# Kernel tuning notes

Measured on AMD Instinct MI355X. Metric: run time of the kernel, lower is better.

## Reference

```python
"""Hybrid streaming-encoder block (1 layer): parallel RWKV-7 time mixing and chunked Gated DeltaNet
branches sharing one pre-norm and one combined input projection, merged Griffin-style by per-channel
sigmoid gates, one output projection, then a gated MLP with a causal depthwise conv, final RMSNorm.

Inputs:  x (BATCH, SEQ, D_MODEL) float32 plus per-layer parameters with a leading DEPTH axis.
Output:  (BATCH, SEQ, D_MODEL).
"""
import jax, jax.numpy as jnp
from jax import lax
import numpy as np

D_MODEL = 1024
BATCH = 8
SEQ = 4096
DEPTH = 1

CHUNK = 64
RWKV_HEADS = 8
RWKV_HEAD_DIM = 64
RWKV_WIDTH = RWKV_HEADS * RWKV_HEAD_DIM
DECAY_LORA = 64
ICLR_LORA = 64
GATE_LORA = 128
GDN_HEADS = 4
GDN_HEAD_DIM = 128
GDN_WIDTH = GDN_HEADS * GDN_HEAD_DIM
GDN_CONV = 4
FFN_HIDDEN = 2816
FFN_CONV = 3
NORM_EPS = 1e-6
L2_EPS = 1e-6
RWKV_GN_EPS = 64e-5

RWKV_SHIFT_WIDTH = 3 * RWKV_WIDTH + DECAY_LORA + ICLR_LORA + GATE_LORA
IN_SPLITS = (RWKV_SHIFT_WIDTH, 3 * GDN_WIDTH, GDN_WIDTH, GDN_HEADS, GDN_HEADS, D_MODEL, D_MODEL)
IN_WIDTH = RWKV_SHIFT_WIDTH + 4 * GDN_WIDTH + 2 * GDN_HEADS + 2 * D_MODEL


def _split(t, sizes):
    cuts = [int(c) for c in np.cumsum(sizes)[:-1]]
    return jnp.split(t, cuts, axis=-1)


def rms_norm(t, gain, eps=NORM_EPS):
    tf = t.astype(jnp.float32)
    y = tf * lax.rsqrt(jnp.mean(tf * tf, axis=-1, keepdims=True) + eps)
    return (y * gain.astype(jnp.float32)).astype(t.dtype)


def l2norm(t):
    tf = t.astype(jnp.float32)
    return (tf * lax.rsqrt(jnp.sum(tf * tf, axis=-1, keepdims=True) + L2_EPS)).astype(t.dtype)


def causal_depthwise_conv(t, w):
    width = w.shape[0]
    T = t.shape[1]
    tp = jnp.pad(t, ((0, 0), (width - 1, 0), (0, 0)))
    out = tp[:, 0:T] * w[0]
    for i in range(1, width):
        out = out + tp[:, i:i + T] * w[i]
    return out


def token_shift(t):
    return jnp.pad(t, ((0, 0), (1, 0), (0, 0)))[:, :-1]


def group_norm_heads(y, w, b):
    yf = y.astype(jnp.float32)
    mean = jnp.mean(yf, axis=-1, keepdims=True)
    var = jnp.mean(jnp.square(yf - mean), axis=-1, keepdims=True)
    yn = (yf - mean) * lax.rsqrt(var + RWKV_GN_EPS)
    H, D = y.shape[-2], y.shape[-1]
    return (yn * w.reshape(H, D) + b.reshape(H, D)).astype(y.dtype)


def wkv7_scan(r, w, k, v, a, b):
    dtype = r.dtype
    B, T, H, D = r.shape
    xs = tuple(jnp.moveaxis(t.astype(jnp.float32), 1, 0) for t in (r, w, k, v, a, b))

    def step(S, inp):
        r_t, w_t, k_t, v_t, a_t, b_t = inp
        sa = jnp.einsum('bhvk,bhk->bhv', S, a_t)
        S = S * w_t[:, :, None, :] + sa[..., None] * b_t[:, :, None, :] + v_t[..., None] * k_t[:, :, None, :]
        y = jnp.einsum('bhvk,bhk->bhv', S, r_t)
        return S, y

    S0 = jnp.zeros((B, H, D, D), jnp.float32)
    _, y = lax.scan(step, S0, xs)
    return jnp.moveaxis(y, 0, 1).astype(dtype)


def rwkv7_mix(p, mu, w0, w2, a0, a2, g2, k_k, k_a, r_k, ln_w, ln_b):
    B, T, _ = p.shape
    p = p + (token_shift(p) - p) * mu
    r, k, v, wl, al, gl = _split(p, (RWKV_WIDTH, RWKV_WIDTH, RWKV_WIDTH, DECAY_LORA, ICLR_LORA, GATE_LORA))
    w_log = -jax.nn.softplus(-(w0 + jnp.tanh(wl) @ w2)) - 0.5
    a = jax.nn.sigmoid(a0 + al @ a2)
    g = jax.nn.sigmoid(gl) @ g2

    def heads(t):
        return t.reshape(B, T, RWKV_HEADS, RWKV_HEAD_DIM)

    kk = l2norm(heads(k * k_k))
    k = k * (1 + (a - 1) * k_a)
    r_h, k_h, v_h, a_h = heads(r), heads(k), heads(v), heads(a)
    decay = jnp.exp(-jnp.exp(heads(w_log).astype(jnp.float32)))
    y = wkv7_scan(r_h, decay, k_h, v_h, -kk, kk * a_h)
    y = group_norm_heads(y, ln_w, ln_b)
    y = y + jnp.sum(r_h * k_h * r_k, axis=-1, keepdims=True) * v_h
    return y.reshape(B, T, RWKV_WIDTH) * g


def chunk_gated_delta_rule(q, k, v, g, beta):
    dtype = v.dtype
    B, T, H, Dk = q.shape
    Dv = v.shape[-1]
    N = T // CHUNK

    def to_chunks(t):
        t = t.astype(jnp.float32).reshape((B, N, CHUNK, H) + t.shape[3:])
        return jnp.moveaxis(t, 3, 1)

    q = to_chunks(q) * (Dk ** -0.5)
    k, v, g, beta = to_chunks(k), to_chunks(v), to_chunks(g), to_chunks(beta)
    gc = jnp.cumsum(g, axis=-1)
    causal = jnp.tril(jnp.ones((CHUNK, CHUNK), bool))
    strict = jnp.tril(jnp.ones((CHUNK, CHUNK), bool), -1)
    diff = gc[..., :, None] - gc[..., None, :]
    decay = jnp.where(causal, jnp.exp(jnp.where(causal, diff, 0.0)), 0.0)
    k_beta = k * beta[..., None]
    v_beta = v * beta[..., None]
    Lmat = jnp.where(strict, jnp.einsum('bhncd,bhnsd->bhncs', k_beta, k) * decay, 0.0)
    eye = jnp.eye(CHUNK, dtype=jnp.float32)
    Tinv = lax.linalg.triangular_solve(Lmat + eye, jnp.broadcast_to(eye, Lmat.shape),
                                       left_side=True, lower=True, unit_diagonal=True)
    u = jnp.einsum('bhncs,bhnsd->bhncd', Tinv, v_beta)
    wk = jnp.einsum('bhncs,bhnsd->bhncd', Tinv, k_beta * jnp.exp(gc)[..., None])
    attn = jnp.where(causal, jnp.einsum('bhncd,bhnsd->bhncs', q, k) * decay, 0.0)
    q_dec = q * jnp.exp(gc)[..., None]
    g_last = gc[..., -1]
    k_dec = k * jnp.exp(g_last[..., None] - gc)[..., None]
    xs = (jnp.moveaxis(q_dec, 2, 0), jnp.moveaxis(wk, 2, 0), jnp.moveaxis(u, 2, 0),
          jnp.moveaxis(attn, 2, 0), jnp.moveaxis(k_dec, 2, 0), jnp.moveaxis(g_last, 2, 0))

    def step(S, inp):
        q_n, w_n, u_n, attn_n, k_n, gl_n = inp
        v_new = u_n - jnp.einsum('bhcd,bhde->bhce', w_n, S)
        o = jnp.einsum('bhcd,bhde->bhce', q_n, S) + jnp.einsum('bhcs,bhse->bhce', attn_n, v_new)
        S = S * jnp.exp(gl_n)[..., None, None] + jnp.einsum('bhcd,bhce->bhde', k_n, v_new)
        return S, o

    S0 = jnp.zeros((B, H, Dk, Dv), jnp.float32)
    _, o = lax.scan(step, S0, xs)
    o = jnp.transpose(o, (1, 0, 3, 2, 4)).reshape(B, T, H, Dv)
    return o.astype(dtype)


def gated_deltanet_mix(qkv, z, a_raw, b_raw, conv_w, a_log, dt_bias, norm_w):
    B, T, _ = qkv.shape
    qkv = jax.nn.silu(causal_depthwise_conv(qkv, conv_w))
    q, k, v = _split(qkv, (GDN_WIDTH, GDN_WIDTH, GDN_WIDTH))
    q = l2norm(q.reshape(B, T, GDN_HEADS, GDN_HEAD_DIM))
    k = l2norm(k.reshape(B, T, GDN_HEADS, GDN_HEAD_DIM))
    v = v.reshape(B, T, GDN_HEADS, GDN_HEAD_DIM)
    beta = jax.nn.sigmoid(b_raw)
    g = -jnp.exp(a_log.astype(jnp.float32)) * jax.nn.softplus(a_raw.astype(jnp.float32) + dt_bias.astype(jnp.float32))
    o = chunk_gated_delta_rule(q, k, v, g, beta)
    o = rms_norm(o, norm_w) * jax.nn.silu(z.reshape(B, T, GDN_HEADS, GDN_HEAD_DIM))
    return o.reshape(B, T, GDN_WIDTH)


def setup_inputs(seed: int = 0) -> dict:
    key = jax.random.key(seed)
    ks = jax.random.split(key, 32)
    L = DEPTH

    def nrm(k, shape, scale):
        return jax.random.normal(k, shape, jnp.float32) * scale

    dt = jnp.exp(jax.random.uniform(ks[17], (L, GDN_HEADS), minval=float(np.log(1e-3)), maxval=float(np.log(1e-1))))
    return {
        'x': nrm(ks[0], (BATCH, SEQ, D_MODEL), 1.0),
        'norm1_g': 1.0 + nrm(ks[1], (L, D_MODEL), 0.02),
        'w_in': nrm(ks[2], (L, D_MODEL, IN_WIDTH), D_MODEL ** -0.5),
        'rwkv_mu': jax.random.uniform(ks[3], (L, RWKV_SHIFT_WIDTH)),
        'rwkv_w0': jax.random.uniform(ks[4], (L, RWKV_WIDTH), minval=-6.5, maxval=-1.0),
        'rwkv_w2': nrm(ks[5], (L, DECAY_LORA, RWKV_WIDTH), 0.5 * DECAY_LORA ** -0.5),
        'rwkv_a0': nrm(ks[6], (L, RWKV_WIDTH), 0.1),
        'rwkv_a2': nrm(ks[7], (L, ICLR_LORA, RWKV_WIDTH), 0.5 * ICLR_LORA ** -0.5),
        'rwkv_g2': nrm(ks[8], (L, GATE_LORA, RWKV_WIDTH), GATE_LORA ** -0.5),
        'rwkv_k_k': 0.85 + nrm(ks[9], (L, RWKV_WIDTH), 0.05),
        'rwkv_k_a': 1.0 + nrm(ks[10], (L, RWKV_WIDTH), 0.05),
        'rwkv_r_k': nrm(ks[11], (L, RWKV_HEADS, RWKV_HEAD_DIM), 0.1),
        'rwkv_ln_w': 1.0 + nrm(ks[12], (L, RWKV_WIDTH), 0.02),
        'rwkv_ln_b': nrm(ks[13], (L, RWKV_WIDTH), 0.02),
        'rwkv_proj': nrm(ks[14], (L, RWKV_WIDTH, D_MODEL), RWKV_WIDTH ** -0.5),
        'gdn_conv_w': nrm(ks[15], (L, GDN_CONV, 3 * GDN_WIDTH), GDN_CONV ** -0.5),
        'gdn_a_log': jnp.log(jax.random.uniform(ks[16], (L, GDN_HEADS), minval=1.0, maxval=16.0)),
        'gdn_dt_bias': dt + jnp.log(-jnp.expm1(-dt)),
        'gdn_norm_w': 1.0 + nrm(ks[18], (L, GDN_HEAD_DIM), 0.02),
        'gdn_proj': nrm(ks[19], (L, GDN_WIDTH, D_MODEL), GDN_WIDTH ** -0.5),
        'w_out': nrm(ks[20], (L, D_MODEL, D_MODEL), D_MODEL ** -0.5),
        'norm2_g': 1.0 + nrm(ks[21], (L, D_MODEL), 0.02),
        'ffn_up': nrm(ks[22], (L, D_MODEL, 2 * FFN_HIDDEN), D_MODEL ** -0.5),
        'ffn_conv_w': nrm(ks[23], (L, FFN_CONV, 2 * FFN_HIDDEN), FFN_CONV ** -0.5),
        'ffn_down': nrm(ks[24], (L, FFN_HIDDEN, D_MODEL), FFN_HIDDEN ** -0.5),
        'final_g': 1.0 + nrm(ks[25], (D_MODEL,), 0.02),
    }


def reference(x, norm1_g, w_in, rwkv_mu, rwkv_w0, rwkv_w2, rwkv_a0, rwkv_a2, rwkv_g2, rwkv_k_k,
              rwkv_k_a, rwkv_r_k, rwkv_ln_w, rwkv_ln_b, rwkv_proj, gdn_conv_w, gdn_a_log, gdn_dt_bias,
              gdn_norm_w, gdn_proj, w_out, norm2_g, ffn_up, ffn_conv_w, ffn_down, final_g):
    for l in range(DEPTH):
        u = rms_norm(x, norm1_g[l])
        p = u @ w_in[l]
        p_rwkv, qkv, z, a_raw, b_raw, gate_a, gate_b = _split(p, IN_SPLITS)
        y_a = rwkv7_mix(p_rwkv, rwkv_mu[l], rwkv_w0[l], rwkv_w2[l], rwkv_a0[l], rwkv_a2[l], rwkv_g2[l],
                        rwkv_k_k[l], rwkv_k_a[l], rwkv_r_k[l], rwkv_ln_w[l], rwkv_ln_b[l]) @ rwkv_proj[l]
        y_b = gated_deltanet_mix(qkv, z, a_raw, b_raw, gdn_conv_w[l], gdn_a_log[l], gdn_dt_bias[l],
                                 gdn_norm_w[l]) @ gdn_proj[l]
        mixed = jax.nn.sigmoid(gate_a) * y_a + jax.nn.sigmoid(gate_b) * y_b
        x = x + mixed @ w_out[l]
        h = rms_norm(x, norm2_g[l]) @ ffn_up[l]
        h = causal_depthwise_conv(h, ffn_conv_w[l])
        h_gate, h_up = _split(h, (FFN_HIDDEN, FFN_HIDDEN))
        x = x + (jax.nn.silu(h_gate) * h_up) @ ffn_down[l]
    return rms_norm(x, final_g)
```

## Files before the change

kernel.hip:

```cpp
#include <hip/hip_runtime.h>
#include <hip/hip_cooperative_groups.h>
#include <cstdio>
#include <cstdint>
namespace cg = cooperative_groups;
namespace pg8 {
#define PG8_LAS __attribute__((address_space(3)))
typedef unsigned short bf16_t;
typedef short bf16x8 __attribute__((ext_vector_type(8)));
typedef float f32x4 __attribute__((ext_vector_type(4)));
typedef unsigned u32x4 __attribute__((ext_vector_type(4)));
constexpr int BM = 256, BK = 64, HALF = 128, HTB = HALF * BK * 2  , STAGE_BYTES = 8 * HTB, NXCD = 8, WGM = 8;

__host__ __device__ __forceinline__ int lds_byte(int r, int c) { const int st = (r >> 4) * 2 + (c >> 5), rr = r & 15, cc = c & 31, ob = rr * 64 + cc * 2; return st * 1024 + (ob ^ (((ob >> 9) & 1) << 5)); }
__host__ __device__ __forceinline__ void stage_rc(int b, int& R, int& C) { const int st = b / 1024, sb = b % 1024, swz = sb ^ (((sb >> 9) & 1) << 5); R = (st >> 1) * 16 + swz / 64; C = (st & 1) * 32 + (swz % 64) / 2; }
__host__ __device__ __forceinline__ int perm32(int rho) { const int n = rho >> 4, i = rho & 15; return 8 * (i >> 2) + 4 * n + (i & 3); }

struct Unit { int pm, pn; };
struct Gemm { const bf16_t* A; const bf16_t* Bt; int M, N, K; };

struct StaticOrder {
    int nM, nN, nwg, G, c;
    __host__ __device__ void init(int M, int N, int G_, int c_) { nM = M / BM; nN = N / BM; nwg = nM * nN; G = G_; c = c_; }
    __host__ __device__ bool next(int i, Unit& u) const {
        const long L = (long)i * G + c; if (L >= nwg) return false;
// ... 134 lines not shown
typedef float f32x4 __attribute__((ext_vector_type(4)));
typedef float f32x2 __attribute__((ext_vector_type(2)));

constexpr int NWAVES = 8;
constexpr int M_TOK = 32768, TSEQ = 4096, DM = 1024;
constexpr int NP1 = 5888;
constexpr int FFH = 2816, FF2 = 5632;
constexpr size_t MiB = 1u << 20;
constexpr size_t WS_CTL = 0, CTL_ZERO_BYTES = 1 * MiB;
constexpr size_t CTL_RS2 = 256 * 1024, CTL_RS3 = 384 * 1024;
constexpr size_t WS_WIN = 1 * MiB, WS_WPROJ = 13 * MiB, WS_WOUT = 15 * MiB, WS_WLORA = 17 * MiB;
constexpr size_t WS_PG = 18 * MiB, WS_PZ = 146 * MiB, WS_PQ = 178 * MiB, WS_XN = 274 * MiB;
constexpr size_t WS_GV = 338 * MiB, WS_R = 370 * MiB, WS_K = 402 * MiB, WS_V = 434 * MiB, WS_KK = 466 * MiB;
constexpr size_t WS_ALPHA = 498 * MiB, WS_BETA = 499 * MiB;
constexpr size_t WS_BP = 178 * MiB, WS_G = 210 * MiB, WS_WUP = 242 * MiB, WS_WDN = 253 * MiB;
constexpr size_t WS_GQ = 274 * MiB, WS_GK = 306 * MiB;
constexpr size_t WS_YAB = 274 * MiB, WS_MIX = 370 * MiB, WS_X2B = 434 * MiB;
constexpr size_t WS_H = 18 * MiB, WS_ACT = 274 * MiB;
constexpr size_t WS_NEED = 512 * MiB;
constexpr size_t DO_PR = 0, DO_ALORA = 112 * MiB, DO_DEC = 0, DO_Y = 64 * MiB, DO_O = 96 * MiB;

constexpr int LDS_BYTES = 147456;
#ifndef PHMASK
#define PHMASK 0xFFFFu
#endif

__device__ __forceinline__ float bf_lo(unsigned u) { return __uint_as_float(u << 16); }
__device__ __forceinline__ float bf_hi(unsigned u) { return __uint_as_float(u & 0xffff0000u); }
__device__ __forceinline__ unsigned pk2(float lo, float hi) { return pg8::cvt_pk_bf16(lo, hi); }
__device__ __forceinline__ void unpack8(const u32x4 u, float (&f)[8]) {
    f[0] = bf_lo(u.x); f[1] = bf_hi(u.x); f[2] = bf_lo(u.y); f[3] = bf_hi(u.y); f[4] = bf_lo(u.z); f[5] = bf_hi(u.z); f[6] = bf_lo(u.w); f[7] = bf_hi(u.w);
}
__device__ __forceinline__ u32x4 pack8(const float (&f)[8]) { u32x4 o; o.x = pk2(f[0], f[1]); o.y = pk2(f[2], f[3]); o.z = pk2(f[4], f[5]); o.w = pk2(f[6], f[7]); return o; }
__device__ __forceinline__ float sigmoidf_(float x) { return 1.0f / (1.0f + __expf(-x)); }
__device__ __forceinline__ float siluf_(float x) { return x * sigmoidf_(x); }
#define LDS_WAIT() asm volatile("s_waitcnt lgkmcnt(0)" ::: "memory")
#define WG_BAR() do { asm volatile("s_waitcnt lgkmcnt(0)" ::: "memory"); __builtin_amdgcn_s_barrier(); asm volatile("" ::: "memory"); } while (0)

template <int CTRL> __device__ __forceinline__ float dppf(float x) {
    return __int_as_float(__builtin_amdgcn_update_dpp(0, __float_as_int(x), CTRL, 0xF, 0xF, true));
}
__device__ __forceinline__ float red16(float x) { x += dppf<0xB1>(x); x += dppf<0x4E>(x); x += dppf<0x141>(x); x += dppf<0x140>(x); return x; }
__device__ __forceinline__ float red8(float x) { x += dppf<0xB1>(x); x += dppf<0x4E>(x); x += dppf<0x141>(x); return x; }
__device__ __forceinline__ float wave_sum(float v) {
#pragma unroll
    for (int o = 1; o < 64; o <<= 1) v += __shfl_xor(v, o);
    return v;
}

__device__ __forceinline__ void tr_item(const float* __restrict__ W, int ldw, int src_col, int k0, bf16* __restrict__ WT, int ldk, int dst_row,
                                        const float* __restrict__ gain, LAS float* scr, int lane) {
#pragma unroll 8
    for (int i = 0; i < 32; ++i) { const int kk = 2 * i + (lane >> 5); float g = gain ? gain[k0 + kk] : 1.0f;
        scr[kk * 33 + (lane & 31)] = W[(size_t)(k0 + kk) * ldw + src_col + (lane & 31)] * g; }
    LDS_WAIT(); asm volatile("" ::: "memory");
    const int c = lane & 7;
#pragma unroll
    for (int j = 0; j < 4; ++j) { const int n = (lane >> 3) + 8 * j; const LAS float* s = scr + (8 * c) * 33 + n;
        u32x4 o; o.x = pk2(s[0 * 33], s[1 * 33]); o.y = pk2(s[2 * 33], s[3 * 33]); o.z = pk2(s[4 * 33], s[5 * 33]); o.w = pk2(s[6 * 33], s[7 * 33]);
        *(u32x4*)(WT + (size_t)(dst_row + n) * ldk + k0 + 8 * c) = o; }
    LDS_WAIT(); asm volatile("" ::: "memory");
}

struct EpiP1 {
    static constexpr bool PERM = true, AFTER_DRAIN = false;
    bf16 *PR, *PQ, *PZ, *PG;
    __device__ __forceinline__ void operator()(const pg8::f32x4 (&acc)[2][2][4][2], const pg8::Unit& u, int wr, int wc, int fr, int fq) const {
        bf16* base; int ld, ct; const int pn = u.pn;
        if (pn < 7) { base = PR; ld = 1792; ct = pn; } else if (pn < 13) { base = PQ; ld = 1536; ct = pn - 7; } else if (pn < 15) { base = PZ; ld = 512; ct = pn - 13; } else { base = PG; ld = 2048; ct = pn - 15; }
        const int row0 = u.pm * 256 + wr * 64 + fr, col0 = ct * 256 + wc * 32 + 8 * fq;
#pragma unroll
        for (int ai = 0; ai < 2; ++ai)
#pragma unroll
            for (int m = 0; m < 4; ++m) { bf16* rowp = base + (size_t)(row0 + ai * 128 + m * 16) * ld + col0;
#pragma unroll
                for (int bj = 0; bj < 2; ++bj) { const pg8::f32x4 v0 = acc[ai][bj][m][0], v1 = acc[ai][bj][m][1];
                    u32x4 w; w.x = pk2(v0[0], v0[1]); w.y = pk2(v0[2], v0[3]); w.z = pk2(v1[0], v1[1]); w.w = pk2(v1[2], v1[3]);
                    *(u32x4*)(rowp + bj * 128) = w; } }
    }
};
// ... 204 lines not shown
            const float bv = P[256 + rl]; const f32x2 sc = *(const LAS f32x2*)(P + 272);
            float sa = S[0] * k0[0] + S[1] * k0[1] + S[2] * k0[2] + S[3] * k0[3] + S[4] * k1[0] + S[5] * k1[1] + S[6] * k1[2] + S[7] * k1[3];
            float T[8];
#pragma unroll
            for (int e = 0; e < 8; ++e) T[e] = S[e] * sc[1];
            sa = red16(sa);
            const float cc = bv - sc[0] * sa;
            S[0] = T[0] + cc * k0[0]; S[1] = T[1] + cc * k0[1]; S[2] = T[2] + cc * k0[2]; S[3] = T[3] + cc * k0[3];
            S[4] = T[4] + cc * k1[0]; S[5] = T[5] + cc * k1[1]; S[6] = T[6] + cc * k1[2]; S[7] = T[7] + cc * k1[3];
            float o = S[0] * q0[0] + S[1] * q0[1] + S[2] * q0[2] + S[3] * q0[3] + S[4] * q1[0] + S[5] * q1[1] + S[6] * q1[2] + S[7] * q1[3];
            o = red16(o);
            okeep = (kq == st) ? o : okeep;
        }
        { const unsigned short ob = (unsigned short)(pk2(okeep, 0.f) & 0xffffu); O[(mrow0 + (size_t)c * TS + kq) * 512 + colh + 16 * s + rl] = ob; }
        if (c + 1 < NCH) { LAS float* Bn = base + ((c + 1) & 1) * GD_BUF; GD_WRITE(Bn); }
        WG_BAR();
    }
#undef GD_LOAD
#undef GD_WRITE
}

struct Args { const float* in[26]; float* out; unsigned char* ws; int never; int pad; };
enum { I_X = 0, I_N1G, I_WIN, I_MU, I_W0, I_W2, I_A0, I_A2, I_G2, I_KK, I_KA, I_RK, I_LNW, I_LNB, I_RPROJ, I_GCONV, I_ALOG, I_DTB, I_GNW, I_GPROJ, I_WOUT, I_N2G, I_FUP, I_FCONV, I_FDN, I_FING };

__global__ void __launch_bounds__(NWAVES * 64, 2) hybrid_fwd(Args args) {
    extern __shared__ __attribute__((aligned(16))) unsigned char lds_raw[];
    cg::grid_group grid = cg::this_grid();
    LAS unsigned char* lds = (LAS unsigned char*)lds_raw;
    const int tid = threadIdx.x, lane = tid & 63, wave = __builtin_amdgcn_readfirstlane(tid >> 6);
    const int G = gridDim.x, bx = blockIdx.x;
    const int gw = bx * NWAVES + wave, NGW = G * NWAVES;
    unsigned char* ws_top = args.ws; unsigned char* dob_top = (unsigned char*)args.out;
#define DECL_PTRS() \
    unsigned char* ws = ws_top; unsigned char* dob = dob_top; asm volatile("" : "+s"(ws), "+s"(dob)); \
    const float* x = args.in[I_X]; \
    bf16* WIN_T = (bf16*)(ws + WS_WIN); bf16* WPROJ_T = (bf16*)(ws + WS_WPROJ); bf16* WOUT_T = (bf16*)(ws + WS_WOUT); bf16* WLORA_T = (bf16*)(ws + WS_WLORA); \
    bf16* WUP_T = (bf16*)(ws + WS_WUP); bf16* WDN_T = (bf16*)(ws + WS_WDN); \
    bf16* XN = (bf16*)(ws + WS_XN); bf16* PR = (bf16*)(dob + DO_PR); bf16* PQ = (bf16*)(ws + WS_PQ); bf16* PZ = (bf16*)(ws + WS_PZ); bf16* PG = (bf16*)(ws + WS_PG); \
    bf16* Rb = (bf16*)(ws + WS_R); bf16* Kb = (bf16*)(ws + WS_K); bf16* Vb = (bf16*)(ws + WS_V); bf16* KKb = (bf16*)(ws + WS_KK); bf16* ALORA = (bf16*)(dob + DO_ALORA); \
    bf16* GQ = (bf16*)(ws + WS_GQ); bf16* GK = (bf16*)(ws + WS_GK); bf16* GV = (bf16*)(ws + WS_GV); \
    float* ALPHA = (float*)(ws + WS_ALPHA); float* BETA = (float*)(ws + WS_BETA); \
    float* DEC = (float*)(dob + DO_DEC); bf16* BPb = (bf16*)(ws + WS_BP); bf16* Gb = (bf16*)(ws + WS_G); \
    bf16* Yb = (bf16*)(dob + DO_Y); bf16* Ob = (bf16*)(dob + DO_O); \
    bf16* YAB = (bf16*)(ws + WS_YAB); bf16* MIX = (bf16*)(ws + WS_MIX); bf16* X2B = (bf16*)(ws + WS_X2B); \
    bf16* Hh = (bf16*)(ws + WS_H); bf16* ACT = (bf16*)(ws + WS_ACT); \
    float* RS2 = (float*)(ws + CTL_RS2); float* RS3 = (float*)(ws + CTL_RS3); \
    float* X2 = (float*)dob;
#define GRID_BAR() do { __syncthreads(); grid.sync(); } while (0)

    if (PHMASK & (1u << 0)) {
        DECL_PTRS();
        LAS float* scr = (LAS float*)(lds + wave * 8448);
        LAS float* WAB = (LAS float*)(lds + 73728);
        const float* w_in = args.in[I_WIN]; const float* g1 = args.in[I_N1G];
        for (int e = tid; e < 8192; e += 512) { const int k = e >> 3, j = e & 7; WAB[e] = g1[k] * w_in[(size_t)k * 5896 + 3840 + j]; }
        constexpr int IT_A = 16 * 120, IT_B = 16 * 64, IT_P = 8 * 32, IT_O = 16 * 32, NIT = IT_A + IT_B + 2 * IT_P + IT_O;
        for (int it = gw; it < NIT; it += NGW) {
            int r = it;
            if (r < IT_A) { const int kb = r / 120, nb = r % 120; tr_item(w_in, 5896, 32 * nb, 64 * kb, WIN_T, 1024, 32 * nb, g1, scr, lane); continue; } r -= IT_A;
            if (r < IT_B) { const int kb = r / 64, nb = r % 64; tr_item(w_in, 5896, 3848 + 32 * nb, 64 * kb, WIN_T, 1024, 3840 + 32 * nb, g1, scr, lane); continue; } r -= IT_B;
            if (r < IT_P) { const int kb = r / 32, nb = r % 32; tr_item(args.in[I_RPROJ], 1024, 32 * nb, 64 * kb, WPROJ_T, 512, 32 * nb, nullptr, scr, lane); continue; } r -= IT_P;
            if (r < IT_P) { const int kb = r / 32, nb = r % 32; tr_item(args.in[I_GPROJ], 1024, 32 * nb, 64 * kb, WPROJ_T, 512, 1024 + 32 * nb, nullptr, scr, lane); continue; } r -= IT_P;
            { const int kb = r / 32, nb = r % 32; tr_item(args.in[I_WOUT], 1024, 32 * nb, 64 * kb, WOUT_T, 1024, 32 * nb, nullptr, scr, lane); }
        }
        for (int e = bx * 512 + tid; e < 1536 * 256; e += G * 512) {
            const int n = e >> 8, k = e & 255, grp = n >> 9, c = n & 511; float v = 0.f;
            if (grp == 0 && k < 64) v = args.in[I_W2][k * 512 + c];
            else if (grp == 1 && k >= 64 && k < 128) v = args.in[I_A2][(k - 64) * 512 + c];
            else if (grp == 2 && k >= 128) v = args.in[I_G2][(k - 128) * 512 + c];
            WLORA_T[e] = (bf16)(pk2(v, 0.f) & 0xffffu);
        }
        __syncthreads();
        const float* a_log = args.in[I_ALOG]; const float* dtb = args.in[I_DTB];
        for (int m = gw; m < M_TOK; m += NGW) {
            const f32x4* xr = (const f32x4*)(x + (size_t)m * DM) + lane;
            f32x4 v[4]; float ss = 0.f;
#pragma unroll
            for (int j = 0; j < 4; ++j) { v[j] = xr[64 * j]; ss += (v[j][0] * v[j][0] + v[j][1] * v[j][1]) + (v[j][2] * v[j][2] + v[j][3] * v[j][3]); }
            const float rs = __frsqrt_rn(wave_sum(ss) * (1.0f / DM) + 1e-6f);
            float ab[8];
#pragma unroll
            for (int q = 0; q < 8; ++q) ab[q] = 0.f;
            unsigned long long* o8 = (unsigned long long*)(XN + (size_t)m * DM) + lane;
#pragma unroll
            for (int j = 0; j < 4; ++j) {
#pragma unroll
                for (int e = 0; e < 4; ++e) { const int k = 4 * lane + 256 * j + e; const f32x4 wa = *(const LAS f32x4*)(WAB + k * 8), wb = *(const LAS f32x4*)(WAB + k * 8 + 4); const float xv = v[j][e];
                    ab[0] += xv * wa[0]; ab[1] += xv * wa[1]; ab[2] += xv * wa[2]; ab[3] += xv * wa[3]; ab[4] += xv * wb[0]; ab[5] += xv * wb[1]; ab[6] += xv * wb[2]; ab[7] += xv * wb[3]; }
                o8[64 * j] = (unsigned long long)pk2(v[j][0] * rs, v[j][1] * rs) | ((unsigned long long)pk2(v[j][2] * rs, v[j][3] * rs) << 32);
            }
#pragma unroll
            for (int q = 0; q < 8; ++q) ab[q] = wave_sum(ab[q]) * rs;
            if (lane < 4) {
                const float araw = lane == 0 ? ab[0] : lane == 1 ? ab[1] : lane == 2 ? ab[2] : ab[3];
                const float braw = lane == 0 ? ab[4] : lane == 1 ? ab[5] : lane == 2 ? ab[6] : ab[7];
                const float z = araw + dtb[lane]; const float sp = z > 20.f ? z : log1pf(__expf(z));
                const float gg = -__expf(a_log[lane]) * sp;
                ALPHA[(size_t)m * 4 + lane] = __expf(gg); BETA[(size_t)m * 4 + lane] = sigmoidf_(braw);
            }
        }
    }
    GRID_BAR();
    if (PHMASK & (1u << 1)) {
        DECL_PTRS();
        pg8::Gemm g{XN, WIN_T, M_TOK, NP1, DM}; pg8::StaticOrder S; S.init(M_TOK, NP1, G, bx);
        EpiP1 E{PR, PQ, PZ, PG};
        pg8::gemm_phase<EpiP1, pg8::StaticOrder, true, true>(lds, g, S, E);
    }
    GRID_BAR();
    if (PHMASK & (1u << 2)) {
        DECL_PTRS();
        const float* mu = args.in[I_MU]; const float* k_k = args.in[I_KK]; const float* cw = args.in[I_GCONV];
        constexpr int NITEM = (M_TOK / 16) * 7;
        for (int it = gw; it < NITEM; it += NGW) {
            const int part = it % 7, run = it / 7; const size_t m0 = (size_t)run * 16; const bool bstart = (m0 % TSEQ) == 0;
            if (part < 3) {
                const int c = part * 512 + 8 * lane; float mu8[8], kk8[8], prev[8];
#pragma unroll
                for (int e = 0; e < 8; ++e) { mu8[e] = mu[c + e]; kk8[e] = part == 1 ? k_k[8 * lane + e] : 0.f; prev[e] = 0.f; }
                if (!bstart) unpack8(*(const u32x4*)(PR + (m0 - 1) * 1792 + c), prev);
                bf16* dst = part == 0 ? Rb : part == 1 ? Kb : Vb;
                for (int i = 0; i < 16; ++i) { const size_t m = m0 + i; float cur[8], ps[8]; unpack8(*(const u32x4*)(PR + m * 1792 + c), cur);
#pragma unroll
                    for (int e = 0; e < 8; ++e) { ps[e] = cur[e] + (prev[e] - cur[e]) * mu8[e]; prev[e] = cur[e]; }
                    *(u32x4*)(dst + m * 512 + 8 * lane) = pack8(ps);
                    if (part == 1) { float kv[8], ss = 0.f;
#pragma unroll
                        for (int e = 0; e < 8; ++e) { kv[e] = ps[e] * kk8[e]; ss += kv[e] * kv[e]; }
                        ss = red8(ss); const float rn = __frsqrt_rn(ss + 1e-6f);
#pragma unroll
                        for (int e = 0; e < 8; ++e) kv[e] *= rn;
                        *(u32x4*)(KKb + m * 512 + 8 * lane) = pack8(kv); } }
            } else if (part == 3) {
                const int c = 1536 + 4 * lane; float mu4[4], prev[4] = {0.f, 0.f, 0.f, 0.f};
#pragma unroll
                for (int e = 0; e < 4; ++e) mu4[e] = mu[c + e];
                if (!bstart) { const u32x2 u = *(const u32x2*)(PR + (m0 - 1) * 1792 + c); prev[0] = bf_lo(u.x); prev[1] = bf_hi(u.x); prev[2] = bf_lo(u.y); prev[3] = bf_hi(u.y); }
                for (int i = 0; i < 16; ++i) { const size_t m = m0 + i; const u32x2 u = *(const u32x2*)(PR + m * 1792 + c);
                    float cur[4] = {bf_lo(u.x), bf_hi(u.x), bf_lo(u.y), bf_hi(u.y)}, o[4];
#pragma unroll
                    for (int e = 0; e < 4; ++e) { const float ps = cur[e] + (prev[e] - cur[e]) * mu4[e]; prev[e] = cur[e];
                        float r_;
                        if (lane < 16) { const float xc = fminf(fmaxf(ps, -15.f), 15.f); const float t = __expf(2.f * xc); r_ = (t - 1.f) / (t + 1.f); }
                        else if (lane < 32) r_ = ps; else r_ = sigmoidf_(ps);
                        o[e] = r_; }
                    u32x2 w; w.x = pk2(o[0], o[1]); w.y = pk2(o[2], o[3]); *(u32x2*)(ALORA + m * 256 + 4 * lane) = w; }
            } else {
                const int pp = part - 4, c = pp * 512 + 8 * lane; float w0[8], w1[8], w2[8], w3[8], x3[8], x2[8], x1[8];
#pragma unroll
                for (int e = 0; e < 8; ++e) { w0[e] = cw[c + e]; w1[e] = cw[1536 + c + e]; w2[e] = cw[3072 + c + e]; w3[e] = cw[4608 + c + e]; x3[e] = 0.f; x2[e] = 0.f; x1[e] = 0.f; }
                if (!bstart) { unpack8(*(const u32x4*)(PQ + (m0 - 3) * 1536 + c), x3); unpack8(*(const u32x4*)(PQ + (m0 - 2) * 1536 + c), x2); unpack8(*(const u32x4*)(PQ + (m0 - 1) * 1536 + c), x1); }
                bf16* dst = pp == 0 ? GQ : pp == 1 ? GK : GV;
                for (int i = 0; i < 16; ++i) { const size_t m = m0 + i; float x0[8], sv[8], ss = 0.f; unpack8(*(const u32x4*)(PQ + m * 1536 + c), x0);
#pragma unroll
                    for (int e = 0; e < 8; ++e) { const float a = w0[e] * x3[e] + w1[e] * x2[e] + w2[e] * x1[e] + w3[e] * x0[e]; sv[e] = siluf_(a); ss += sv[e] * sv[e]; x3[e] = x2[e]; x2[e] = x1[e]; x1[e] = x0[e]; }
                    if (pp < 2) { ss = red16(ss); const float rn = __frsqrt_rn(ss + 1e-6f) * (pp == 0 ? 0.08838834764831845f : 1.0f);
#pragma unroll
                        for (int e = 0; e < 8; ++e) sv[e] *= rn; }
                    *(u32x4*)(dst + m * 512 + 8 * lane) = pack8(sv); }
            }
        }
    }
    GRID_BAR();
    if (PHMASK & (1u << 3)) {
        DECL_PTRS();
        int kl = 256; asm volatile("" : "+s"(kl));
        pg8::Gemm g{ALORA, WLORA_T, M_TOK, 1536, kl}; pg8::StaticOrder S; S.init(M_TOK, 1536, G, bx);
        EpiP3 E{DEC, Kb, KKb, BPb, Gb, args.in[I_W0], args.in[I_A0], args.in[I_KA]};
        pg8::gemm_phase<EpiP3, pg8::StaticOrder, true, true>(lds, g, S, E);
    }
    GRID_BAR();
    if (PHMASK & (1u << 4)) {
        DECL_PTRS();
        if (wave < 4) rwkv_scan((LAS float*)lds, Rb, Kb, KKb, BPb, DEC, Vb, Yb, tid, lane, wave);
        else gdn_scan((LAS float*)lds, GQ, GK, GV, ALPHA, BETA, Ob, tid, lane, wave);
    }
    GRID_BAR();
    if (PHMASK & (1u << 5)) {
        DECL_PTRS();
        LAS float* scr = (LAS float*)(lds + wave * 8448);
        constexpr int IT_U = 16 * 176, IT_D = 44 * 32;
        for (int it = gw; it < IT_U + IT_D; it += NGW) {
            if (it < IT_U) { const int kb = it / 176, nb = it % 176; const int n0 = 32 * nb; const int hn = n0 < FFH ? n0 : n0 - FFH;
                const int drow = 256 * (hn / 128) + (hn % 128) + (n0 < FFH ? 0 : 128);
                tr_item(args.in[I_FUP], FF2, n0, 64 * kb, WUP_T, 1024, drow, args.in[I_N2G], scr, lane); }
            else { const int r = it - IT_U; const int kb = r / 32, nb = r % 32; tr_item(args.in[I_FDN], 1024, 32 * nb, 64 * kb, WDN_T, FFH, 32 * nb, nullptr, scr, lane); }
        }
        const float* ln_w = args.in[I_LNW]; const float* ln_b = args.in[I_LNB]; const float* r_k = args.in[I_RK]; const float* gnw = args.in[I_GNW];
        const int c = 8 * lane; float lw[8], lb[8], rk[8], nw[8];
#pragma unroll
        for (int e = 0; e < 8; ++e) { lw[e] = ln_w[c + e]; lb[e] = ln_b[c + e]; rk[e] = r_k[c + e]; nw[e] = gnw[(c + e) & 127]; }
        for (int m = gw; m < M_TOK; m += NGW) {
            const size_t off = (size_t)m * 512 + c;
            float y[8], r[8], k[8], v[8], g[8], o[8];
            unpack8(*(const u32x4*)(Yb + off), y); unpack8(*(const u32x4*)(Rb + off), r); unpack8(*(const u32x4*)(Kb + off), k); unpack8(*(const u32x4*)(Vb + off), v); unpack8(*(const u32x4*)(Gb + off), g);
            float s = 0.f, bon = 0.f;
#pragma unroll
            for (int e = 0; e < 8; ++e) { s += y[e]; bon += r[e] * k[e] * rk[e]; }
            s = red8(s); bon = red8(bon); const float mean = s * (1.0f / 64.0f); float q = 0.f;
#pragma unroll
            for (int e = 0; e < 8; ++e) { y[e] -= mean; q += y[e] * y[e]; }
            q = red8(q); const float rstd = __frsqrt_rn(q * (1.0f / 64.0f) + 64e-5f);
#pragma unroll
            for (int e = 0; e < 8; ++e) o[e] = ((y[e] * rstd) * lw[e] + lb[e] + bon * v[e]) * g[e];
            *(u32x4*)(YAB + off) = pack8(o);
            float ov[8], z[8]; unpack8(*(const u32x4*)(Ob + off), ov); unpack8(*(const u32x4*)(PZ + off), z);
            float ms = 0.f;
#pragma unroll
            for (int e = 0; e < 8; ++e) ms += ov[e] * ov[e];
            ms = red16(ms); const float rn = __frsqrt_rn(ms * (1.0f / 128.0f) + 1e-6f);
#pragma unroll
            for (int e = 0; e < 8; ++e) o[e] = ov[e] * rn * nw[e] * siluf_(z[e]);
            *(u32x4*)(YAB + (size_t)M_TOK * 512 + off) = pack8(o);
        }
    }
    GRID_BAR();
    if (PHMASK & (1u << 6)) {
        DECL_PTRS();
        pg8::Gemm g{YAB, WPROJ_T, 2 * M_TOK, 2048, 512}; PairOrder S; S.init(G, bx);
        EpiP6 E{PG, MIX};
        pg8::gemm_phase<EpiP6, PairOrder, true, true>(lds, g, S, E);
    }
    GRID_BAR();
    if (PHMASK & (1u << 7)) {
        DECL_PTRS();
        pg8::Gemm g{MIX, WOUT_T, M_TOK, 1024, 1024}; pg8::StaticOrder S; S.init(M_TOK, 1024, G, bx);
        EpiRes E{x, X2, X2B, RS2, 0};
        pg8::gemm_phase<EpiRes, pg8::StaticOrder, true, true>(lds, g, S, E);
    }
    GRID_BAR();
    for (int hh = 0; hh < 2; ++hh) {
        const int roff = hh * 16384;
        if (PHMASK & (1u << 8)) {
        DECL_PTRS();
            pg8::Gemm g{X2B + (size_t)roff * 1024, WUP_T, 16384, FF2, 1024}; pg8::StaticOrder S; S.init(16384, FF2, G, bx);
            EpiP8 E{Hh, RS2, roff};
            pg8::gemm_phase<EpiP8, pg8::StaticOrder, true, true>(lds, g, S, E);
        }
        GRID_BAR();
        if (PHMASK & (1u << 9)) {
        DECL_PTRS();
            const float* fcw = args.in[I_FCONV];
            constexpr int NITEM = (16384 / 16) * 6;
            for (int it = gw; it < NITEM; it += NGW) {
                const int q = it % 6, run = it / 6; const int L = lane + 64 * q; if (L >= 352) continue;
                const int hu = 8 * L, j = L >> 4, cg_ = 256 * j + 8 * (L & 15), cu_ = cg_ + 128;
                float wg0[8], wg1[8], wg2[8], wu0[8], wu1[8], wu2[8], g1[8], g2[8], u1[8], u2[8];
#pragma unroll
                for (int e = 0; e < 8; ++e) { wg0[e] = fcw[hu + e]; wg1[e] = fcw[FF2 + hu + e]; wg2[e] = fcw[2 * FF2 + hu + e];
                    wu0[e] = fcw[FFH + hu + e]; wu1[e] = fcw[FF2 + FFH + hu + e]; wu2[e] = fcw[2 * FF2 + FFH + hu + e]; g1[e] = 0.f; g2[e] = 0.f; u1[e] = 0.f; u2[e] = 0.f; }
                const size_t l0 = (size_t)run * 16; const bool bstart = ((roff + l0) % TSEQ) == 0;
                if (!bstart) { unpack8(*(const u32x4*)(Hh + (l0 - 2) * FF2 + cg_), g2); unpack8(*(const u32x4*)(Hh + (l0 - 1) * FF2 + cg_), g1);
                               unpack8(*(const u32x4*)(Hh + (l0 - 2) * FF2 + cu_), u2); unpack8(*(const u32x4*)(Hh + (l0 - 1) * FF2 + cu_), u1); }
                for (int i = 0; i < 16; ++i) { const size_t l = l0 + i; float g0[8], u0[8], o[8];
                    unpack8(*(const u32x4*)(Hh + l * FF2 + cg_), g0); unpack8(*(const u32x4*)(Hh + l * FF2 + cu_), u0);
#pragma unroll
                    for (int e = 0; e < 8; ++e) { const float cgv = wg0[e] * g2[e] + wg1[e] * g1[e] + wg2[e] * g0[e]; const float cuv = wu0[e] * u2[e] + wu1[e] * u1[e] + wu2[e] * u0[e];
                        o[e] = siluf_(cgv) * cuv; g2[e] = g1[e]; g1[e] = g0[e]; u2[e] = u1[e]; u1[e] = u0[e]; }
                    *(u32x4*)(ACT + l * FFH + hu) = pack8(o); }
            }
        }
        GRID_BAR();
        if (PHMASK & (1u << 10)) {
        DECL_PTRS();
            pg8::Gemm g{ACT, WDN_T, 16384, 1024, FFH}; pg8::StaticOrder S; S.init(16384, 1024, G, bx);
            EpiRes E{X2, X2, nullptr, RS3, roff};
            pg8::gemm_phase<EpiRes, pg8::StaticOrder, true, true>(lds, g, S, E);
        }
        GRID_BAR();
    }
    if (PHMASK & (1u << 11)) {
        DECL_PTRS();
        const float* fg = args.in[I_FING];
        f32x4 gv[4];
#pragma unroll
        for (int j = 0; j < 4; ++j) gv[j] = *((const f32x4*)fg + lane + 64 * j);
        for (int m = gw; m < M_TOK; m += NGW) {
            const float rs = __frsqrt_rn(RS3[m] * (1.0f / DM) + 1e-6f);
            f32x4* xr = (f32x4*)(X2 + (size_t)m * DM) + lane;
#pragma unroll
            for (int j = 0; j < 4; ++j) { f32x4 v = xr[64 * j]; v = v * rs * gv[j]; xr[64 * j] = v; }
        }
    }
    if (args.never) grid.sync();
}

extern "C" void kernel_launch(void* const* d_in, const int* in_sizes, int n_in, void* d_out, int out_size, void* d_ws, size_t ws_size, hipStream_t stream) {
    static int grid = 0;
    if (grid == 0) {
        if (n_in != 26 || in_sizes[0] != M_TOK * DM || out_size != M_TOK * DM || ws_size < WS_NEED) {
            fprintf(stderr, "kernel_launch: unexpected problem (n_in %d, in0 %d, out %d, ws %zu); nothing launched\n", n_in, n_in > 0 ? in_sizes[0] : -1, out_size, ws_size); grid = -1; return; }
        int dev = 0, cus = 0, per_cu = 0;
        hipGetDevice(&dev); hipDeviceGetAttribute(&cus, hipDeviceAttributeMultiprocessorCount, dev);
        hipFuncSetAttribute((const void*)hybrid_fwd, hipFuncAttributeMaxDynamicSharedMemorySize, LDS_BYTES);
        hipOccupancyMaxActiveBlocksPerMultiprocessor(&per_cu, (const void*)hybrid_fwd, NWAVES * 64, LDS_BYTES);
        (void)hipGetLastError();
        if (per_cu < 1) per_cu = 1;
        grid = cus;
        if (grid != 256) fprintf(stderr, "kernel_launch: %d CUs (expected 256)\n", grid);
    }
    if (grid < 0) return;
    hipMemsetAsync((char*)d_ws + WS_CTL, 0, CTL_ZERO_BYTES, stream);
    Args a{};
    for (int i = 0; i < 26; ++i) a.in[i] = (const float*)d_in[i];
    a.out = (float*)d_out; a.ws = (unsigned char*)d_ws; a.never = 0; a.pad = 0;
    void* kargs[] = {&a};
    hipError_t e = hipLaunchCooperativeKernel((const void*)hybrid_fwd, dim3(grid), dim3(NWAVES * 64), kargs, LDS_BYTES, stream);
    if (e != hipSuccess) fprintf(stderr, "cooperative launch failed: %s (grid %d)\n", hipGetErrorString(e), grid);
}
```

Measured before the change: 3.000 ms.

## Replace cooperative grid sync with XCD-hierarchical barrier and batch elementwise loads

Swaps cg grid.sync for a custom two-level barrier: each block counts in at a per-XCD counter, one leader per XCD advances a top-level counter, and waiters spin on generation words. This is meant to cut the cost of the many grid-wide barriers between phases. The change also prefetches 16 rows of input into registers before the elementwise shift, conv and activation loops and unrolls those loops. It makes sigmoid and tanh use a fast reciprocal, hides GEMM K from the compiler so it is not specialised, and processes four rows per wave in the final norm. The barrier relies on atomics and spin timeouts on the workspace and could hang or race if assumptions about co-residency or zeroed counters fail; the fast reciprocal and extra register pressure may change precision and occupancy.

```diff
diff --git a/kernel.hip b/kernel.hip
--- a/kernel.hip
+++ b/kernel.hip
@@ -190,7 +190,7 @@
     f[0] = bf_lo(u.x); f[1] = bf_hi(u.x); f[2] = bf_lo(u.y); f[3] = bf_hi(u.y); f[4] = bf_lo(u.z); f[5] = bf_hi(u.z); f[6] = bf_lo(u.w); f[7] = bf_hi(u.w);
 }
 __device__ __forceinline__ u32x4 pack8(const float (&f)[8]) { u32x4 o; o.x = pk2(f[0], f[1]); o.y = pk2(f[2], f[3]); o.z = pk2(f[4], f[5]); o.w = pk2(f[6], f[7]); return o; }
-__device__ __forceinline__ float sigmoidf_(float x) { return 1.0f / (1.0f + __expf(-x)); }
+__device__ __forceinline__ float sigmoidf_(float x) { return __builtin_amdgcn_rcpf(1.0f + __expf(-x)); }
 __device__ __forceinline__ float siluf_(float x) { return x * sigmoidf_(x); }
 #define LDS_WAIT() asm volatile("s_waitcnt lgkmcnt(0)" ::: "memory")
 #define WG_BAR() do { asm volatile("s_waitcnt lgkmcnt(0)" ::: "memory"); __builtin_amdgcn_s_barrier(); asm volatile("" ::: "memory"); } while (0)
@@ -204,6 +204,74 @@
 #pragma unroll
     for (int o = 1; o < 64; o <<= 1) v += __shfl_xor(v, o);
     return v;
+}
+
+#define GAS __attribute__((address_space(1)))
+#define XB_TMO      128
+#define XB_XCNT(j)  (256  + 64 * (j))
+#define XB_XSUB(j)  (1280 + 64 * (j))
+#define XB_XGEN(j)  (2304 + 64 * (j))
+#define XB_TOP      3328
+#define XB_TOPGEN   3392
+#define XCD_BAR_WORDS 3456
+#define XB_SPIN_CAP (1u << 18)
+
+__device__ __forceinline__ unsigned xb_ld(unsigned* p)              { return __hip_atomic_load(p, __ATOMIC_RELAXED, __HIP_MEMORY_SCOPE_AGENT); }
+__device__ __forceinline__ unsigned xb_add(unsigned* p, unsigned v) { return __hip_atomic_fetch_add(p, v, __ATOMIC_RELAXED, __HIP_MEMORY_SCOPE_AGENT); }
+__device__ __forceinline__ unsigned xb_xcc_id() { return (unsigned)__builtin_amdgcn_s_getreg((3 << 11) | 20) & 0xFu; }
+#define XB_SPIN(cond, bar) do { unsigned _sp = 0; while (cond) { __builtin_amdgcn_s_sleep(1); \
+    if ((++_sp & 255u) == 0u) { if (xb_ld(&(bar)[XB_TMO])) break; if (_sp > XB_SPIN_CAP) { atomicAdd(&(bar)[XB_TMO], 1u); break; } } } } while (0)
+
+struct XcdBarrier {
+    unsigned* bar; unsigned x;
+    volatile LAS unsigned* st;
+};
+
+__device__ __forceinline__ XcdBarrier xcd_barrier_post(unsigned* bar, volatile LAS unsigned* st) {
+    XcdBarrier b; b.bar = bar; b.x = xb_xcc_id(); b.st = st;
+    if (threadIdx.x == 0) (void)xb_add(&bar[XB_XCNT(b.x)], 1u);
+    return b;
+}
+__device__ __forceinline__ void xcd_barrier_complete(unsigned* bar, unsigned x, unsigned& nloc, unsigned& nx) {
+    const unsigned G = gridDim.x * gridDim.y * gridDim.z;
+    unsigned sum, cnt, mine, sp = 0u;
+    for (;;) {
+        sum = 0u; cnt = 0u; mine = 0u;
+#pragma unroll
+        for (unsigned j = 0; j < 16; ++j) { const unsigned c = xb_ld(&bar[XB_XCNT(j)]); sum += c; cnt += (c > 0u) ? 1u : 0u; mine = (j == x) ? c : mine; }
+        if (sum == G) break;
+        __builtin_amdgcn_s_sleep(1);
+        if ((++sp & 255u) == 0u) { if (xb_ld(&bar[XB_TMO])) break; if (sp > XB_SPIN_CAP) { atomicAdd(&bar[XB_TMO], 1u); break; } }
+    }
+    nloc = mine > 0u ? mine : 1u; nx = cnt > 0u ? cnt : 1u;
+}
+
+__device__ __forceinline__ void xcd_barrier(const XcdBarrier& b) {
+    asm volatile("s_waitcnt vmcnt(0)" ::: "memory");
+    __syncthreads();
+    if (threadIdx.x == 0) {
+        unsigned* bar = b.bar;
+        __builtin_amdgcn_s_waitcnt(0);
+        unsigned nloc = b.st[0], nx = b.st[1];
+        const unsigned old = xb_add(&bar[XB_XSUB(b.x)], 1u);
+        const unsigned gen = old / nloc;
+        if (old + 1u == (gen + 1u) * nloc) {
+            __builtin_amdgcn_fence(__ATOMIC_RELEASE, "agent");
+            asm volatile("s_waitcnt vmcnt(0)" ::: "memory");
+            const unsigned og = xb_add(&bar[XB_TOP], 1u);
+            const unsigned tg = og / nx;
+            if (og + 1u == (tg + 1u) * nx) xb_add(&bar[XB_TOPGEN], 1u);
+            else XB_SPIN(xb_ld(&bar[XB_TOPGEN]) == tg, bar);
+            __builtin_amdgcn_fence(__ATOMIC_ACQUIRE, "agent");
+            xb_add(&bar[XB_XGEN(b.x)], 1u);
+            asm volatile("s_waitcnt vmcnt(0)" ::: "memory");
+        } else {
+            XB_SPIN(xb_ld(&bar[XB_XGEN(b.x)]) == gen, bar);
+            __builtin_amdgcn_fence(__ATOMIC_ACQUIRE, "agent");
+            asm volatile("s_waitcnt vmcnt(0)" ::: "memory");
+        }
+    }
+    __syncthreads();
 }
 
 __device__ __forceinline__ void tr_item(const float* __restrict__ W, int ldw, int src_col, int k0, bf16* __restrict__ WT, int ldk, int dst_row,
@@ -474,7 +542,8 @@
     const int gw = bx * NWAVES + wave, NGW = G * NWAVES;
     unsigned char* ws_top = args.ws; unsigned char* dob_top = (unsigned char*)args.out;
 #define DECL_PTRS() \
-    unsigned char* ws = ws_top; unsigned char* dob = dob_top; asm volatile("" : "+s"(ws), "+s"(dob)); \
+    GAS unsigned char* wsg = (GAS unsigned char*)ws_top; GAS unsigned char* dobg = (GAS unsigned char*)dob_top; asm volatile("" : "+s"(wsg), "+s"(dobg)); \
+    unsigned char* ws = (unsigned char*)wsg; unsigned char* dob = (unsigned char*)dobg; \
     const float* x = args.in[I_X]; \
     bf16* WIN_T = (bf16*)(ws + WS_WIN); bf16* WPROJ_T = (bf16*)(ws + WS_WPROJ); bf16* WOUT_T = (bf16*)(ws + WS_WOUT); bf16* WLORA_T = (bf16*)(ws + WS_WLORA); \
     bf16* WUP_T = (bf16*)(ws + WS_WUP); bf16* WDN_T = (bf16*)(ws + WS_WDN); \
@@ -488,7 +557,16 @@
     bf16* Hh = (bf16*)(ws + WS_H); bf16* ACT = (bf16*)(ws + WS_ACT); \
     float* RS2 = (float*)(ws + CTL_RS2); float* RS3 = (float*)(ws + CTL_RS3); \
     float* X2 = (float*)dob;
+    if (tid < 64) ((LAS unsigned*)(lds + 131072))[tid] = 0u;
+    __syncthreads();
+    XcdBarrier bar = xcd_barrier_post((unsigned*)(ws_top + 16384), (volatile LAS unsigned*)(lds + 131072 + 64));
+    if (tid == 0) { unsigned nloc, nx; xcd_barrier_complete(bar.bar, bar.x, nloc, nx); bar.st[0] = nloc; bar.st[1] = nx; }
+    __syncthreads();
+#ifdef USE_CG
 #define GRID_BAR() do { __syncthreads(); grid.sync(); } while (0)
+#else
+#define GRID_BAR() xcd_barrier(bar)
+#endif
 
     if (PHMASK & (1u << 0)) {
         DECL_PTRS();
@@ -545,7 +623,8 @@
     GRID_BAR();
     if (PHMASK & (1u << 1)) {
         DECL_PTRS();
-        pg8::Gemm g{XN, WIN_T, M_TOK, NP1, DM}; pg8::StaticOrder S; S.init(M_TOK, NP1, G, bx);
+        int kq_ = DM; asm volatile("" : "+s"(kq_));
+        pg8::Gemm g{XN, WIN_T, M_TOK, NP1, kq_}; pg8::StaticOrder S; S.init(M_TOK, NP1, G, bx);
         EpiP1 E{PR, PQ, PZ, PG};
         pg8::gemm_phase<EpiP1, pg8::StaticOrder, true, true>(lds, g, S, E);
     }
@@ -558,48 +637,63 @@
             const int part = it % 7, run = it / 7; const size_t m0 = (size_t)run * 16; const bool bstart = (m0 % TSEQ) == 0;
             if (part < 3) {
                 const int c = part * 512 + 8 * lane; float mu8[8], kk8[8], prev[8];
+                u32x4 raw[16];
+                { const bf16* pl = PR + m0 * 1792 + c; asm volatile("" : "+v"(pl));
+#pragma unroll
+                for (int i = 0; i < 16; ++i) raw[i] = *(const u32x4*)(pl + i * 1792); }
 #pragma unroll
                 for (int e = 0; e < 8; ++e) { mu8[e] = mu[c + e]; kk8[e] = part == 1 ? k_k[8 * lane + e] : 0.f; prev[e] = 0.f; }
                 if (!bstart) unpack8(*(const u32x4*)(PR + (m0 - 1) * 1792 + c), prev);
-                bf16* dst = part == 0 ? Rb : part == 1 ? Kb : Vb;
-                for (int i = 0; i < 16; ++i) { const size_t m = m0 + i; float cur[8], ps[8]; unpack8(*(const u32x4*)(PR + m * 1792 + c), cur);
+                bf16* dst = (part == 0 ? Rb : part == 1 ? Kb : Vb) + m0 * 512 + 8 * lane; bf16* dkk = KKb + m0 * 512 + 8 * lane; asm volatile("" : "+v"(dst), "+v"(dkk));
+#pragma unroll
+                for (int i = 0; i < 16; ++i) { float cur[8], ps[8]; unpack8(raw[i], cur);
 #pragma unroll
                     for (int e = 0; e < 8; ++e) { ps[e] = cur[e] + (prev[e] - cur[e]) * mu8[e]; prev[e] = cur[e]; }
-                    *(u32x4*)(dst + m * 512 + 8 * lane) = pack8(ps);
+                    *(u32x4*)(dst + i * 512) = pack8(ps);
                     if (part == 1) { float kv[8], ss = 0.f;
 #pragma unroll
                         for (int e = 0; e < 8; ++e) { kv[e] = ps[e] * kk8[e]; ss += kv[e] * kv[e]; }
                         ss = red8(ss); const float rn = __frsqrt_rn(ss + 1e-6f);
 #pragma unroll
                         for (int e = 0; e < 8; ++e) kv[e] *= rn;
-                        *(u32x4*)(KKb + m * 512 + 8 * lane) = pack8(kv); } }
+                        *(u32x4*)(dkk + i * 512) = pack8(kv); } }
             } else if (part == 3) {
                 const int c = 1536 + 4 * lane; float mu4[4], prev[4] = {0.f, 0.f, 0.f, 0.f};
+                u32x2 raw[16];
+                { const bf16* pl = PR + m0 * 1792 + c; asm volatile("" : "+v"(pl));
+#pragma unroll
+                for (int i = 0; i < 16; ++i) raw[i] = *(const u32x2*)(pl + i * 1792); }
 #pragma unroll
                 for (int e = 0; e < 4; ++e) mu4[e] = mu[c + e];
                 if (!bstart) { const u32x2 u = *(const u32x2*)(PR + (m0 - 1) * 1792 + c); prev[0] = bf_lo(u.x); prev[1] = bf_hi(u.x); prev[2] = bf_lo(u.y); prev[3] = bf_hi(u.y); }
-                for (int i = 0; i < 16; ++i) { const size_t m = m0 + i; const u32x2 u = *(const u32x2*)(PR + m * 1792 + c);
+                bf16* dal = ALORA + m0 * 256 + 4 * lane; asm volatile("" : "+v"(dal));
+#pragma unroll
+                for (int i = 0; i < 16; ++i) { const u32x2 u = raw[i];
                     float cur[4] = {bf_lo(u.x), bf_hi(u.x), bf_lo(u.y), bf_hi(u.y)}, o[4];
 #pragma unroll
                     for (int e = 0; e < 4; ++e) { const float ps = cur[e] + (prev[e] - cur[e]) * mu4[e]; prev[e] = cur[e];
-                        float r_;
-                        if (lane < 16) { const float xc = fminf(fmaxf(ps, -15.f), 15.f); const float t = __expf(2.f * xc); r_ = (t - 1.f) / (t + 1.f); }
-                        else if (lane < 32) r_ = ps; else r_ = sigmoidf_(ps);
-                        o[e] = r_; }
-                    u32x2 w; w.x = pk2(o[0], o[1]); w.y = pk2(o[2], o[3]); *(u32x2*)(ALORA + m * 256 + 4 * lane) = w; }
+                        const float xc = fminf(fmaxf(ps, -15.f), 15.f); const float t = __expf(2.f * xc); const float th = (t - 1.f) * __builtin_amdgcn_rcpf(t + 1.f);
+                        const float sg = sigmoidf_(ps);
+                        o[e] = lane < 16 ? th : (lane < 32 ? ps : sg); }
+                    u32x2 w; w.x = pk2(o[0], o[1]); w.y = pk2(o[2], o[3]); *(u32x2*)(dal + i * 256) = w; }
             } else {
                 const int pp = part - 4, c = pp * 512 + 8 * lane; float w0[8], w1[8], w2[8], w3[8], x3[8], x2[8], x1[8];
+                u32x4 raw[16];
+                { const bf16* pl = PQ + m0 * 1536 + c; asm volatile("" : "+v"(pl));
+#pragma unroll
+                for (int i = 0; i < 16; ++i) raw[i] = *(const u32x4*)(pl + i * 1536); }
 #pragma unroll
                 for (int e = 0; e < 8; ++e) { w0[e] = cw[c + e]; w1[e] = cw[1536 + c + e]; w2[e] = cw[3072 + c + e]; w3[e] = cw[4608 + c + e]; x3[e] = 0.f; x2[e] = 0.f; x1[e] = 0.f; }
                 if (!bstart) { unpack8(*(const u32x4*)(PQ + (m0 - 3) * 1536 + c), x3); unpack8(*(const u32x4*)(PQ + (m0 - 2) * 1536 + c), x2); unpack8(*(const u32x4*)(PQ + (m0 - 1) * 1536 + c), x1); }
-                bf16* dst = pp == 0 ? GQ : pp == 1 ? GK : GV;
-                for (int i = 0; i < 16; ++i) { const size_t m = m0 + i; float x0[8], sv[8], ss = 0.f; unpack8(*(const u32x4*)(PQ + m * 1536 + c), x0);
+                bf16* dst = (pp == 0 ? GQ : pp == 1 ? GK : GV) + m0 * 512 + 8 * lane; asm volatile("" : "+v"(dst));
+#pragma unroll
+                for (int i = 0; i < 16; ++i) { float x0[8], sv[8], ss = 0.f; unpack8(raw[i], x0);
 #pragma unroll
                     for (int e = 0; e < 8; ++e) { const float a = w0[e] * x3[e] + w1[e] * x2[e] + w2[e] * x1[e] + w3[e] * x0[e]; sv[e] = siluf_(a); ss += sv[e] * sv[e]; x3[e] = x2[e]; x2[e] = x1[e]; x1[e] = x0[e]; }
                     if (pp < 2) { ss = red16(ss); const float rn = __frsqrt_rn(ss + 1e-6f) * (pp == 0 ? 0.08838834764831845f : 1.0f);
 #pragma unroll
                         for (int e = 0; e < 8; ++e) sv[e] *= rn; }
-                    *(u32x4*)(dst + m * 512 + 8 * lane) = pack8(sv); }
+                    *(u32x4*)(dst + i * 512) = pack8(sv); }
             }
         }
     }
@@ -659,28 +753,32 @@
     GRID_BAR();
     if (PHMASK & (1u << 6)) {
         DECL_PTRS();
-        pg8::Gemm g{YAB, WPROJ_T, 2 * M_TOK, 2048, 512}; PairOrder S; S.init(G, bx);
+        int kq_ = 512; asm volatile("" : "+s"(kq_));
+        pg8::Gemm g{YAB, WPROJ_T, 2 * M_TOK, 2048, kq_}; PairOrder S; S.init(G, bx);
         EpiP6 E{PG, MIX};
         pg8::gemm_phase<EpiP6, PairOrder, true, true>(lds, g, S, E);
     }
     GRID_BAR();
     if (PHMASK & (1u << 7)) {
         DECL_PTRS();
-        pg8::Gemm g{MIX, WOUT_T, M_TOK, 1024, 1024}; pg8::StaticOrder S; S.init(M_TOK, 1024, G, bx);
+        int kq_ = 1024; asm volatile("" : "+s"(kq_));
+        pg8::Gemm g{MIX, WOUT_T, M_TOK, 1024, kq_}; pg8::StaticOrder S; S.init(M_TOK, 1024, G, bx);
         EpiRes E{x, X2, X2B, RS2, 0};
         pg8::gemm_phase<EpiRes, pg8::StaticOrder, true, true>(lds, g, S, E);
     }
     GRID_BAR();
+#pragma unroll 1
     for (int hh = 0; hh < 2; ++hh) {
         const int roff = hh * 16384;
         if (PHMASK & (1u << 8)) {
         DECL_PTRS();
-            pg8::Gemm g{X2B + (size_t)roff * 1024, WUP_T, 16384, FF2, 1024}; pg8::StaticOrder S; S.init(16384, FF2, G, bx);
+            int kq_ = 1024; asm volatile("" : "+s"(kq_));
+        pg8::Gemm g{X2B + (size_t)roff * 1024, WUP_T, 16384, FF2, kq_}; pg8::StaticOrder S; S.init(16384, FF2, G, bx);
             EpiP8 E{Hh, RS2, roff};
             pg8::gemm_phase<EpiP8, pg8::StaticOrder, true, true>(lds, g, S, E);
         }
         GRID_BAR();
-        if (PHMASK & (1u << 9)) {
+            if (PHMASK & (1u << 9)) {
         DECL_PTRS();
             const float* fcw = args.in[I_FCONV];
             constexpr int NITEM = (16384 / 16) * 6;
@@ -694,34 +792,48 @@
                 const size_t l0 = (size_t)run * 16; const bool bstart = ((roff + l0) % TSEQ) == 0;
                 if (!bstart) { unpack8(*(const u32x4*)(Hh + (l0 - 2) * FF2 + cg_), g2); unpack8(*(const u32x4*)(Hh + (l0 - 1) * FF2 + cg_), g1);
                                unpack8(*(const u32x4*)(Hh + (l0 - 2) * FF2 + cu_), u2); unpack8(*(const u32x4*)(Hh + (l0 - 1) * FF2 + cu_), u1); }
-                for (int i = 0; i < 16; ++i) { const size_t l = l0 + i; float g0[8], u0[8], o[8];
-                    unpack8(*(const u32x4*)(Hh + l * FF2 + cg_), g0); unpack8(*(const u32x4*)(Hh + l * FF2 + cu_), u0);
-#pragma unroll
-                    for (int e = 0; e < 8; ++e) { const float cgv = wg0[e] * g2[e] + wg1[e] * g1[e] + wg2[e] * g0[e]; const float cuv = wu0[e] * u2[e] + wu1[e] * u1[e] + wu2[e] * u0[e];
-                        o[e] = siluf_(cgv) * cuv; g2[e] = g1[e]; g1[e] = g0[e]; u2[e] = u1[e]; u1[e] = u0[e]; }
-                    *(u32x4*)(ACT + l * FFH + hu) = pack8(o); }
+#pragma unroll
+                for (int hb = 0; hb < 2; ++hb) {
+                    u32x4 rg[8], ru[8];
+                    const bf16* ph = Hh + (l0 + hb * 8) * FF2 + cg_; bf16* pa = ACT + (l0 + hb * 8) * FFH + hu; asm volatile("" : "+v"(ph), "+v"(pa));
+#pragma unroll
+                    for (int i = 0; i < 8; ++i) { rg[i] = *(const u32x4*)(ph + i * FF2); ru[i] = *(const u32x4*)(ph + i * FF2 + 128); }
+#pragma unroll
+                    for (int i = 0; i < 8; ++i) { float g0[8], u0[8], o[8];
+                        unpack8(rg[i], g0); unpack8(ru[i], u0);
+#pragma unroll
+                        for (int e = 0; e < 8; ++e) { const float cgv = wg0[e] * g2[e] + wg1[e] * g1[e] + wg2[e] * g0[e]; const float cuv = wu0[e] * u2[e] + wu1[e] * u1[e] + wu2[e] * u0[e];
+                            o[e] = siluf_(cgv) * cuv; g2[e] = g1[e]; g1[e] = g0[e]; u2[e] = u1[e]; u1[e] = u0[e]; }
+                        *(u32x4*)(pa + i * FFH) = pack8(o); }
+                }
             }
         }
         GRID_BAR();
-        if (PHMASK & (1u << 10)) {
-        DECL_PTRS();
-            pg8::Gemm g{ACT, WDN_T, 16384, 1024, FFH}; pg8::StaticOrder S; S.init(16384, 1024, G, bx);
+            if (PHMASK & (1u << 10)) {
+        DECL_PTRS();
+            int kq_ = FFH; asm volatile("" : "+s"(kq_));
+        pg8::Gemm g{ACT, WDN_T, 16384, 1024, kq_}; pg8::StaticOrder S; S.init(16384, 1024, G, bx);
             EpiRes E{X2, X2, nullptr, RS3, roff};
             pg8::gemm_phase<EpiRes, pg8::StaticOrder, true, true>(lds, g, S, E);
         }
         GRID_BAR();
-    }
+        }
     if (PHMASK & (1u << 11)) {
         DECL_PTRS();
         const float* fg = args.in[I_FING];
         f32x4 gv[4];
 #pragma unroll
         for (int j = 0; j < 4; ++j) gv[j] = *((const f32x4*)fg + lane + 64 * j);
-        for (int m = gw; m < M_TOK; m += NGW) {
-            const float rs = __frsqrt_rn(RS3[m] * (1.0f / DM) + 1e-6f);
-            f32x4* xr = (f32x4*)(X2 + (size_t)m * DM) + lane;
-#pragma unroll
-            for (int j = 0; j < 4; ++j) { f32x4 v = xr[64 * j]; v = v * rs * gv[j]; xr[64 * j] = v; }
+        for (int m = gw; m < M_TOK; m += 4 * NGW) {
+            f32x4 v[4][4]; float rs[4];
+#pragma unroll
+            for (int q = 0; q < 4; ++q) { const int mm = m + q * NGW; rs[q] = RS3[mm];
+#pragma unroll
+                for (int j = 0; j < 4; ++j) v[q][j] = *((const f32x4*)(X2 + (size_t)mm * DM) + lane + 64 * j); }
+#pragma unroll
+            for (int q = 0; q < 4; ++q) { const int mm = m + q * NGW; const float r_ = __frsqrt_rn(rs[q] * (1.0f / DM) + 1e-6f);
+#pragma unroll
+                for (int j = 0; j < 4; ++j) *((f32x4*)(X2 + (size_t)mm * DM) + lane + 64 * j) = v[q][j] * r_ * gv[j]; }
         }
     }
     if (args.never) grid.sync();
```

Result: faster. 2.623 ms (-12.5%).
